# Optimization experiments

Hardware: AMD Instinct MI355X
Metric: run time of the kernel (lower is better)

## Reference

```python
"""Two-layer bidirectional hybrid encoder trunk with parallel head groups.

Each layer is a pre-RMSNorm residual block modulated by a per-sequence conditioning
vector c (adaLN shift / scale / gate). One combined input projection feeds three
parallel token mixers that all read the same modulated input:
  A) LongNet-style dilated sliding-window attention with ALiBi; three (window, dilation)
     branches (128,1), (512,4), (2048,16) merged by their softmax denominators,
  B) PoolFormer-style multi-scale centred mean pooling (windows 2,4,8,16) minus identity,
     per-group linear map and per-channel scale,
  C) NATTEN-style 2-D neighbourhood attention over a (ROWS x 64) token grid with a learned
     2-D relative position bias.
Mixer outputs are concatenated over head groups and sent through one output projection,
then a conditioned SwiGLU FFN follows. A final RMSNorm closes the trunk.

Inputs: x (BATCH, SEQ, D_MODEL), c (BATCH, D_MODEL), per-layer stacked weights.
Output: (BATCH, SEQ, D_MODEL).
"""
import jax, jax.numpy as jnp
from jax import lax
import numpy as np

D_MODEL = 1024
BATCH = 8
SEQ = 4096
DEPTH = 2

HEAD_DIM = 64
N_HEADS_A = 6
N_HEADS_C = 6
WIDTH_A = N_HEADS_A * HEAD_DIM
WIDTH_C = N_HEADS_C * HEAD_DIM
WIDTH_B = D_MODEL - WIDTH_A - WIDTH_C
POOL_WINDOWS = (2, 4, 8, 16)
N_POOL_GROUPS = len(POOL_WINDOWS)
POOL_GROUP_DIM = WIDTH_B // N_POOL_GROUPS
DILATED_CONFIGS = ((128, 1), (512, 4), (2048, 16))
GRID_W = 64
NA_ROWS_MAX = 8
NA_COLS = 16
D_FF = -(-(8 * D_MODEL) // (3 * 256)) * 256
PROJ_WIDTH = 3 * WIDTH_A + WIDTH_B + 3 * WIDTH_C
EPS = 1e-6
NEG = -1e30


def rmsnorm(x, g):
    xf = x.astype(jnp.float32)
    y = xf * lax.rsqrt(jnp.mean(xf * xf, axis=-1, keepdims=True) + EPS)
    return (y * g.astype(jnp.float32)).astype(x.dtype)


def to_heads(a, n_heads):
    b, s, _ = a.shape
    return a.reshape(b, s, n_heads, HEAD_DIM).transpose(0, 2, 1, 3)


def from_heads(a):
    b, h, s, d = a.shape
    return a.transpose(0, 2, 1, 3).reshape(b, s, h * d)


def dilated_window_branch(q, k, v, slopes, window, dil):
    """Bidirectional dilated window: query t attends to t + j*dil, |j| <= window/(2*dil).
    Positions are regrouped by t mod dil so the pattern becomes a banded window of
    +-half positions inside each residue subsequence, evaluated on 3-block bands.
    Returns normalised output (B,H,S,hd) and log-sum-exp (B,H,S), both float32."""
    B, H, S, hd = q.shape
    half = window // (2 * dil)
    blk = half
    chunk = dil * blk
    L = -(-S // chunk) * chunk
    n = L // dil
    nb = n // blk

    def prep(a):
        a = jnp.pad(a, ((0, 0), (0, 0), (0, L - S), (0, 0)))
        a = a.reshape(B, H, n, dil, hd).transpose(0, 1, 3, 2, 4)
        return a.reshape(B, H, dil, nb, blk, hd)

    def band(a):
        z = jnp.zeros_like(a[:, :, :, :1])
        prev = jnp.concatenate([z, a[:, :, :, :-1]], axis=3)
        nxt = jnp.concatenate([a[:, :, :, 1:], z], axis=3)
        return jnp.concatenate([prev, a, nxt], axis=4)

    qb = prep(q)
    kn = band(prep(k))
    vn = band(prep(v))

    qi = jnp.arange(nb)[:, None] * blk + jnp.arange(blk)[None, :]
    ki = (jnp.arange(nb)[:, None] - 1) * blk + jnp.arange(3 * blk)[None, :]
    rel = ki[:, None, :] - qi[:, :, None]
    kpos = ki[None] * dil + jnp.arange(dil)[:, None, None]
    kvalid = (ki >= 0)[None] & (kpos < S)
    allowed = (jnp.abs(rel) <= half)[None] & kvalid[:, :, None, :]
    dist = (jnp.abs(rel) * dil).astype(jnp.float32)

    s = jnp.einsum('bhrnqd,bhrnkd->bhrnqk', qb, kn,
                   preferred_element_type=jnp.float32) * (hd ** -0.5)
    s = s - slopes[None, :, None, None, None, None] * dist[None, None, None]
    s = jnp.where(allowed[None, None], s, NEG)
    m = jnp.max(s, axis=-1, keepdims=True)
    p = jnp.exp(s - m)
    den = jnp.sum(p, axis=-1)
    o = jnp.einsum('bhrnqk,bhrnkd->bhrnqd', p.astype(v.dtype), vn,
                   preferred_element_type=jnp.float32) / den[..., None]
    lse = m[..., 0] + jnp.log(den)
    o = o.reshape(B, H, dil, n, hd).transpose(0, 1, 3, 2, 4).reshape(B, H, L, hd)[:, :, :S]
    lse = lse.reshape(B, H, dil, n).transpose(0, 1, 3, 2).reshape(B, H, L)[:, :, :S]
    return o, lse


def dilated_mixture_attention(q, k, v):
    """LongNet mixture of dilations: branch outputs weighted by their softmax denominators."""
    n_h = q.shape[1]
    slopes = 2.0 ** (-8.0 * (jnp.arange(n_h, dtype=jnp.float32) + 1.0) / n_h)
    outs, lses = [], []
    for window, dil in DILATED_CONFIGS:
        o, lse = dilated_window_branch(q, k, v, slopes, window, dil)
        outs.append(o)
        lses.append(lse)
    w = jax.nn.softmax(jnp.stack(lses, axis=0), axis=0)
    return jnp.sum(w[..., None] * jnp.stack(outs, axis=0), axis=0)


def neighbourhood_attention(q, k, v, rpb):
    """2-D neighbourhood attention on the (ROWS, GRID_W) grid; window min(8,ROWS) x 16,
    clamped inside the grid; key/value rows gathered per query row; rpb (H, 15, 31)."""
    B, H, S, hd = q.shape
    R = S // GRID_W
    wr = min(NA_ROWS_MAX, R)
    q = q.reshape(B, H, R, GRID_W, hd)
    k = k.reshape(B, H, R, GRID_W, hd)
    v = v.reshape(B, H, R, GRID_W, hd)
    rows = jnp.arange(R)
    rstart = jnp.clip(rows - wr // 2, 0, R - wr)
    krow = rstart[:, None] + jnp.arange(wr)[None, :]
    kg = k[:, :, krow]
    vg = v[:, :, krow]
    cols = jnp.arange(GRID_W)
    cstart = jnp.clip(cols - NA_COLS // 2, 0, GRID_W - NA_COLS)
    col_in = (cols[None, :] >= cstart[:, None]) & (cols[None, :] < cstart[:, None] + NA_COLS)
    s = jnp.einsum('bhrqd,bhrikd->bhrqik', q, kg,
                   preferred_element_type=jnp.float32) * (hd ** -0.5)
    dr = krow - rows[:, None] + (NA_ROWS_MAX - 1)
    dc = jnp.clip(cols[None, :] - cols[:, None] + NA_COLS - 1, 0, 2 * NA_COLS - 2)
    bias = rpb[:, dr[:, None, :, None], dc[None, :, None, :]]
    s = s + bias[None].astype(jnp.float32)
    s = jnp.where(col_in[:, None, :], s, NEG)
    p = jax.nn.softmax(s, axis=(-2, -1))
    o = jnp.einsum('bhrqik,bhrikd->bhrqd', p.astype(v.dtype), vg,
                   preferred_element_type=jnp.float32)
    return o.reshape(B, H, S, hd)


def multiscale_pool(u, w_pool, pool_scale):
    """Centred mean pooling (valid positions only) minus identity, per-group linear, per-channel scale.
    u: (B,S,WIDTH_B); w_pool: (G,gd,gd); pool_scale: (WIDTH_B,)."""
    B, S, _ = u.shape
    uf = u.astype(jnp.float32)
    csum = jnp.concatenate([jnp.zeros((B, 1, WIDTH_B), jnp.float32), jnp.cumsum(uf, axis=1)], axis=1)
    t = jnp.arange(S)
    outs = []
    for g, w in enumerate(POOL_WINDOWS):
        lo = jnp.clip(t - w // 2, 0, S - 1)
        hi = jnp.clip(t + w // 2 - 1, 0, S - 1)
        seg = csum[:, :, g * POOL_GROUP_DIM:(g + 1) * POOL_GROUP_DIM]
        tot = seg[:, hi + 1] - seg[:, lo]
        cnt = (hi - lo + 1).astype(jnp.float32)
        outs.append(tot / cnt[None, :, None])
    pooled = jnp.concatenate(outs, axis=-1) - uf
    pooled = pooled.reshape(B, S, N_POOL_GROUPS, POOL_GROUP_DIM)
    y = jnp.einsum('bsgc,gcd->bsgd', pooled, w_pool.astype(jnp.float32)).reshape(B, S, WIDTH_B)
    return y * pool_scale.astype(jnp.float32)


def setup_inputs(seed: int = 0) -> dict:
    key = jax.random.key(seed)
    ks = jax.random.split(key, 16)
    f32 = jnp.float32
    nrm = lambda k, shape, sc: jax.random.normal(k, shape, f32) * sc
    return {
        "x": nrm(ks[0], (BATCH, SEQ, D_MODEL), 1.0),
        "c": nrm(ks[1], (BATCH, D_MODEL), 1.0),
        "w_ada": nrm(ks[2], (DEPTH, D_MODEL, 6 * D_MODEL), D_MODEL ** -0.5),
        "b_ada": nrm(ks[3], (DEPTH, 6 * D_MODEL), 0.02),
        "norm_mix": 1.0 + nrm(ks[4], (DEPTH, D_MODEL), 0.05),
        "w_in": nrm(ks[5], (DEPTH, D_MODEL, PROJ_WIDTH), D_MODEL ** -0.5),
        "norm_a_out": 1.0 + nrm(ks[6], (DEPTH, WIDTH_A), 0.05),
        "norm_c_out": 1.0 + nrm(ks[7], (DEPTH, WIDTH_C), 0.05),
        "w_pool": nrm(ks[8], (DEPTH, N_POOL_GROUPS, POOL_GROUP_DIM, POOL_GROUP_DIM), POOL_GROUP_DIM ** -0.5),
        "pool_scale": 1.0 + nrm(ks[9], (DEPTH, WIDTH_B), 0.1),
        "rpb": nrm(ks[10], (DEPTH, N_HEADS_C, 2 * NA_ROWS_MAX - 1, 2 * NA_COLS - 1), 0.1),
        "w_out": nrm(ks[11], (DEPTH, D_MODEL, D_MODEL), D_MODEL ** -0.5),
        "norm_ffn": 1.0 + nrm(ks[12], (DEPTH, D_MODEL), 0.05),
        "w_ffn_in": nrm(ks[13], (DEPTH, D_MODEL, 2 * D_FF), D_MODEL ** -0.5),
        "w_ffn_out": nrm(ks[14], (DEPTH, D_FF, D_MODEL), D_FF ** -0.5),
        "norm_final": 1.0 + nrm(ks[15], (D_MODEL,), 0.05),
    }


def reference(x, c, w_ada, b_ada, norm_mix, w_in, norm_a_out, norm_c_out, w_pool,
              pool_scale, rpb, w_out, norm_ffn, w_ffn_in, w_ffn_out, norm_final):
    dt = x.dtype
    c_act = jax.nn.silu(c)
    splits = np.cumsum([WIDTH_A, WIDTH_A, WIDTH_A, WIDTH_B, WIDTH_C, WIDTH_C]).tolist()
    for l in range(DEPTH):
        mod = c_act @ w_ada[l] + b_ada[l]
        sh1, sc1, g1, sh2, sc2, g2 = jnp.split(mod, 6, axis=-1)

        h = rmsnorm(x, norm_mix[l]) * (1.0 + sc1[:, None]) + sh1[:, None]
        z = h @ w_in[l]
        qa, ka, va, ub, qc, kc, vc = jnp.split(z, splits, axis=-1)

        oa = dilated_mixture_attention(to_heads(qa, N_HEADS_A), to_heads(ka, N_HEADS_A),
                                       to_heads(va, N_HEADS_A))
        oa = rmsnorm(from_heads(oa), norm_a_out[l]).astype(dt)
        ob = multiscale_pool(ub, w_pool[l], pool_scale[l]).astype(dt)
        oc = neighbourhood_attention(to_heads(qc, N_HEADS_C), to_heads(kc, N_HEADS_C),
                                     to_heads(vc, N_HEADS_C), rpb[l])
        oc = rmsnorm(from_heads(oc), norm_c_out[l]).astype(dt)

        mix = jnp.concatenate([oa, ob, oc], axis=-1) @ w_out[l]
        x = x + g1[:, None] * mix

        h2 = rmsnorm(x, norm_ffn[l]) * (1.0 + sc2[:, None]) + sh2[:, None]
        gate, up = jnp.split(h2 @ w_ffn_in[l], 2, axis=-1)
        ffn = (jax.nn.silu(gate) * up) @ w_ffn_out[l]
        x = x + g2[:, None] * ffn
    return rmsnorm(x, norm_final)
```

## Files before the change

kernel.hip:

```cpp
#include <hip/hip_runtime.h>
#include <hip/hip_cooperative_groups.h>
#include <cstdio>
#include <cstdint>
namespace cg = cooperative_groups;
#ifndef MK_PER_PHASE
#define MK_PER_PHASE 0
#endif
namespace pg8 {
#define PG8_LAS __attribute__((address_space(3)))
typedef unsigned short bf16_t;
typedef short bf16x8 __attribute__((ext_vector_type(8)));
typedef float f32x4 __attribute__((ext_vector_type(4)));
typedef unsigned u32x4 __attribute__((ext_vector_type(4)));
constexpr int BM = 256, BK = 64, HALF = 128, HTB = HALF * BK * 2  , STAGE_BYTES = 8 * HTB, NXCD = 8, WGM = 8;

__host__ __device__ __forceinline__ int lds_byte(int r, int c) { const int st = (r >> 4) * 2 + (c >> 5), rr = r & 15, cc = c & 31, ob = rr * 64 + cc * 2; return st * 1024 + (ob ^ (((ob >> 9) & 1) << 5)); }
__host__ __device__ __forceinline__ void stage_rc(int b, int& R, int& C) { const int st = b / 1024, sb = b % 1024, swz = sb ^ (((sb >> 9) & 1) << 5); R = (st >> 1) * 16 + swz / 64; C = (st & 1) * 32 + (swz % 64) / 2; }
__host__ __device__ __forceinline__ int perm32(int rho) { const int n = rho >> 4, i = rho & 15; return 8 * (i >> 2) + 4 * n + (i & 3); }

struct Unit { int pm, pn; };
struct Gemm { const bf16_t* A; const bf16_t* Bt; int M, N, K; };

struct StaticOrder {
    int nM, nN, nwg, G, c;
// ... 197 lines not shown
#undef PG8_SB
#undef PG8_STAGE
#undef PG8_LDA
#undef PG8_LDB
#undef PG8_MMA
#undef PG8_WAIT_V
#undef PG8_WAIT_L
#undef PG8_BAR
#undef PG8_SCHED
}
}

#define LAS __attribute__((address_space(3)))
typedef unsigned short bf16_t;
typedef short bf16x8 __attribute__((ext_vector_type(8)));
typedef short s16x4 __attribute__((ext_vector_type(4)));
typedef float f32x4 __attribute__((ext_vector_type(4)));
typedef float f32x16 __attribute__((ext_vector_type(16)));
typedef unsigned u32x4 __attribute__((ext_vector_type(4)));
typedef unsigned u32x2 __attribute__((ext_vector_type(2)));

constexpr int NWAVES = 8, NTHR = 512;
constexpr int NB = 8, SEQ = 4096, DM = 1024, MTOK = NB * SEQ, PW = 2560, FF = 2816, NLAYER = 2;
constexpr int LDS_BYTES = 147456;
constexpr float EPS = 1e-6f, LOG2E = 1.4426950408889634f, LN2 = 0.6931471805599453f;
constexpr size_t MiB = 1u << 20;
constexpr size_t WS_MOD = 0;
constexpr size_t WS_BAR = 512 * 1024;
constexpr size_t WS_W = 1 * MiB, W_LAYER = 24 * MiB;
constexpr size_t W_IN = 0, W_OUT = 5 * MiB, W_FI = 7 * MiB, W_FO = 18 * MiB;
constexpr size_t WS_H = 49 * MiB;
constexpr size_t WS_Z = 113 * MiB;
constexpr size_t ZSEG = (size_t)48 * 4096 * 64;
constexpr size_t WS_MIX = 273 * MiB;
constexpr size_t WS_ACT = 113 * MiB;
constexpr size_t WS_OBR = 337 * MiB, OBR_STRIDE = 24 * MiB;
constexpr size_t WS_LSE = 433 * MiB;
constexpr size_t WS_X = 440 * MiB;
constexpr size_t WS_END = 504 * MiB;
static_assert(WS_ACT + (size_t)MTOK * FF * 2 <= WS_OBR && WS_Z + (size_t)MTOK * PW * 2 <= WS_MIX && W_FO + (size_t)DM * FF * 2 <= W_LAYER, "ws map");

__device__ __forceinline__ float wave_sum(float v) {
#pragma unroll
    for (int o = 1; o < 64; o <<= 1) v += __shfl_xor(v, o);
    return v;
}
__device__ __forceinline__ unsigned f2bf(float f) { unsigned u = __builtin_bit_cast(unsigned, f); return (u + 0x7fffu + ((u >> 16) & 1u)) >> 16; }
// ... 112 lines not shown
#pragma unroll
        for (int j = 0; j < 2; ++j) { const int col = 8 * lane + 512 * j;
            float gg[8], aa[8], bb[8];
#pragma unroll
            for (int q = 0; q < 2; ++q) { const f32x4 gv = *(const f32x4*)(g + col + 4 * q);
                f32x4 scv = (f32x4){0.f, 0.f, 0.f, 0.f}, shv = scv;
                if (!FINAL) { scv = *(const f32x4*)(sc + (size_t)b * 6144 + col + 4 * q); shv = *(const f32x4*)(sh + (size_t)b * 6144 + col + 4 * q); }
#pragma unroll
                for (int e = 0; e < 4; ++e) { gg[4 * q + e] = gv[e]; aa[4 * q + e] = 1.0f + scv[e]; bb[4 * q + e] = shv[e]; } }
#pragma unroll
            for (int r = 0; r < NR; ++r) {
                float y[8];
#pragma unroll
                for (int e = 0; e < 4; ++e) { const unsigned w = raw[r][j][e]; y[2 * e] = bf_lo(w) * rstd[r] * gg[2 * e]; y[2 * e + 1] = bf_hi(w) * rstd[r] * gg[2 * e + 1]; }
                if (!FINAL) {
#pragma unroll
                    for (int e = 0; e < 8; ++e) y[e] = y[e] * aa[e] + bb[e]; }
                if (FINAL) { float* o = outF + (size_t)(m + r) * DM + col; *(f32x4*)o = (f32x4){y[0], y[1], y[2], y[3]}; *(f32x4*)(o + 4) = (f32x4){y[4], y[5], y[6], y[7]}; }
                else { u32x4 w; w.x = pk2(y[0], y[1]); w.y = pk2(y[2], y[3]); w.z = pk2(y[4], y[5]); w.w = pk2(y[6], y[7]); *(u32x4*)(H + (size_t)(m + r) * DM + col) = w; } } }
#pragma unroll
        for (int r = 0; r < NR; ++r) { raw[r][0] = nxt[r][0]; raw[r][1] = nxt[r][1]; }
    }
}
__device__ __forceinline__ void pool_phase(const Args& a, int l, LAS unsigned char* lds, int tid) {
    const bf16_t* UB = (const bf16_t*)(a.ws + WS_Z) + 6 * ZSEG; bf16_t* MIX = (bf16_t*)(a.ws + WS_MIX);
    constexpr int PLP = 528, WTP = 144;
    LAS bf16_t* us = (LAS bf16_t*)lds;
    LAS unsigned char* plb = lds + 40960;
    LAS unsigned char* wt = lds + 40960 + 64 * PLP;
    static_assert(40960 + 64 * PLP + 256 * WTP <= 131072, "pool LDS map");
    const int G = gridDim.x; int unit = blockIdx.x;
    if (unit >= 512) return;
    const int c = tid & 255, g = c >> 6, th = tid >> 8, hw = 1 << g;
    const int wave = tid >> 6, lane = tid & 63, r = lane & 31, hh = lane >> 5, mg = wave & 3, mt = wave >> 2;
    { const float* wp = a.w_pool + (size_t)l * 4 * 4096;
      for (int i = tid; i < 4 * 4096; i += NTHR) { const int gg = i >> 12, cc = (i >> 6) & 63, dd = i & 63; *(LAS bf16_t*)(wt + (gg * 64 + dd) * WTP + cc * 2) = (bf16_t)f2bf(wp[i]); } }
    const float psc0 = a.pool_scale[l * 256 + mg * 64 + r], psc1 = a.pool_scale[l * 256 + mg * 64 + 32 + r];
    u32x4 pre[5];
#define POOL_LOAD(unit_) do { const int b_ = (unit_) >> 6, t0_ = ((unit_) & 63) * 64; _Pragma("unroll") for (int i_ = 0; i_ < 5; ++i_) { const int q_ = tid + NTHR * i_, rr_ = q_ >> 5, ch_ = q_ & 31, t_ = t0_ - 8 + rr_; \
        pre[i_] = (u32x4){0u, 0u, 0u, 0u}; if (t_ >= 0 && t_ < SEQ) pre[i_] = *(const u32x4*)(UB + (size_t)(b_ * SEQ + t_) * 256 + ch_ * 8); } } while (0)
    POOL_LOAD(unit);
#define US(row_) __builtin_bit_cast(float, (unsigned)us[(row_) * 256 + c] << 16)
    for (; unit < 512; unit += G) {
        const int b = unit >> 6, t0 = (unit & 63) * 64;
        __syncthreads();
#pragma unroll
        for (int i = 0; i < 5; ++i) { const int q = tid + NTHR * i, rr = q >> 5, ch = q & 31; *(LAS u32x4*)(us + rr * 256 + ch * 8) = pre[i]; }
        __syncthreads();
        if (unit + G < 512) POOL_LOAD(unit + G);
        { const int tt0 = th * 32; float s = 0.f;
          for (int q = tt0 + 8 - hw; q <= tt0 + 8 + hw - 1; ++q) s += US(q);
          for (int tt = tt0; tt < tt0 + 32; tt += 4) {
              float av[4], bv[4], cv[4], ic[4];
#pragma unroll
              for (int e = 0; e < 4; ++e) { av[e] = US(tt + e + 8 + hw); bv[e] = US(tt + e + 8 - hw); cv[e] = US(tt + e + 8);
                  const int t = t0 + tt + e; int lo = t - hw; if (lo < 0) lo = 0; int hi = t + hw - 1; if (hi > SEQ - 1) hi = SEQ - 1; ic[e] = __builtin_amdgcn_rcpf((float)(hi - lo + 1)); }
#pragma unroll
              for (int e = 0; e < 4; ++e) { *(LAS bf16_t*)(plb + (tt + e) * PLP + c * 2) = (bf16_t)f2bf(s * ic[e] - cv[e]); s += av[e] - bv[e]; } } }
        __syncthreads();
        {
          const LAS unsigned char* ap = plb + (32 * mt + r) * PLP + (mg * 64 + 8 * hh) * 2;
          const LAS unsigned char* bp = wt + (mg * 64 + r) * WTP + (8 * hh) * 2;
          f32x16 y0, y1;
#pragma unroll
          for (int i = 0; i < 16; ++i) { y0[i] = 0.f; y1[i] = 0.f; }
#pragma unroll
          for (int s4 = 0; s4 < 4; ++s4) { const bf16x8 af = *(const LAS bf16x8*)(ap + 32 * s4), b0 = *(const LAS bf16x8*)(bp + 32 * s4), b1 = *(const LAS bf16x8*)(bp + 32 * WTP + 32 * s4);
              y0 = __builtin_amdgcn_mfma_f32_32x32x16_bf16(af, b0, y0, 0, 0, 0); y1 = __builtin_amdgcn_mfma_f32_32x32x16_bf16(af, b1, y1, 0, 0, 0); }
          bf16_t* op = MIX + (size_t)(b * SEQ + t0 + 32 * mt + 4 * hh) * DM + 384 + mg * 64 + r;
#pragma unroll
          for (int i = 0; i < 16; ++i) { const int tk = (i & 3) + 8 * (i >> 2); op[(size_t)tk * DM] = (bf16_t)f2bf(y0[i] * psc0); op[(size_t)tk * DM + 32] = (bf16_t)f2bf(y1[i] * psc1); } }
    }
#undef US
#undef POOL_LOAD
    __syncthreads();
}

constexpr int VP = 144;
constexpr int KT_OFF = 0, VT_OFF = 384 * VP, RPB_OFF = 2 * 384 * VP;
static_assert(RPB_OFF + 6 * 15 * 31 * 4 <= 131072, "attention LDS map");
struct PassDesc { int mode, b, h, ls, res, i0, r0, sub; };
#define D_KRLO(d_) rstart_of((d_).r0)
#define D_KRHI(d_) (rstart_of((d_).r0 + 3) + 7)
__device__ __forceinline__ int rstart_of(int r) { int s = r - 4; return s < 0 ? 0 : (s > 56 ? 56 : s); }
__device__ __forceinline__ s16x4 vtr(const LAS unsigned char* p) { return __builtin_bit_cast(s16x4, __builtin_amdgcn_ds_read_tr16_b64_v4i16((LAS s16x4*)p)); }
constexpr int NA_UNITS = 48 * 3 * 16, NC_UNITS = 48 * 16;

__device__ __forceinline__ void get_pass(int s, int nA, PassDesc& d) {
    const int x = blockIdx.x & 7, li = blockIdx.x >> 3, G = gridDim.x; const bool xa = (G == 256);
    d.mode = 0; d.b = 0; d.h = 0; d.ls = 0; d.res = 0; d.i0 = 0; d.r0 = 0; d.sub = 0;
    if (s < nA) { const int ia = xa ? li + 32 * s : (int)blockIdx.x + s * G, bh = (xa ? 6 * x : 0) + ia / 48, u = ia % 48, br = u >> 4, q = u & 15; d.mode = 0; d.b = bh / 6; d.h = bh % 6; d.ls = 2 * br;
        const int cpr = 16 >> d.ls;
        d.res = q / cpr; d.i0 = (q % cpr) * 256; }
    else { const int c = s - nA, ic = xa ? li + 32 * (c >> 1) : (int)blockIdx.x + (c >> 1) * G, bh = (xa ? 6 * x : 0) + ic / 16, quad = ic & 15; d.mode = 1; d.b = bh / 6; d.h = bh % 6; d.sub = c & 1; d.r0 = 4 * quad; }
}
__device__ __forceinline__ int pass_qtok(const PassDesc& d, int wave, int lane) {
    const int r = lane & 31;
    return d.mode == 0 ? (((d.i0 + 32 * wave + r) << d.ls) + d.res) : ((d.r0 + 2 * (wave >> 2) + (r >> 4)) * 64 + 16 * (wave & 3) + (r & 15));
}
__device__ __forceinline__ void attn_load_kv(const PassDesc& d, const bf16_t* Z, int tid, u32x4 (&kr)[6], u32x4 (&vr)[6]) {
    const bf16_t* Kb = Z + (size_t)(d.mode == 0 ? 1 : 4) * ZSEG + (size_t)(d.b * 6 + d.h) * SEQ * 64;
    const int n = SEQ >> d.ls;
#pragma unroll
    for (int i = 0; i < 6; ++i) { const int q = tid + NTHR * i, row = q >> 3, ch = q & 7; int tok;
        if (d.mode == 0) { int j = d.i0 - 64 + row; j = j < 0 ? 0 : (j > n - 1 ? n - 1 : j); tok = (j << d.ls) + d.res; }
        else { const int krhi_ = D_KRHI(d); int kr_ = D_KRLO(d) + 6 * d.sub + (row >> 6); kr_ = kr_ > krhi_ ? krhi_ : kr_; tok = kr_ * 64 + (row & 63); }
        const bf16_t* p = Kb + tok * 64 + ch * 8; kr[i] = *(const u32x4*)p; vr[i] = *(const u32x4*)(p + ZSEG); }
}
__device__ __forceinline__ void attn_load_q(const PassDesc& d, const bf16_t* Z, int wave, int lane, bf16x8 (&qf)[4]) {
    const bf16_t* qp = Z + (size_t)(d.mode == 0 ? 0 : 3) * ZSEG + ((size_t)(d.b * 6 + d.h) * SEQ + pass_qtok(d, wave, lane)) * 64 + 8 * (lane >> 5);
#pragma unroll
    for (int s = 0; s < 4; ++s) qf[s] = *(const bf16x8*)(qp + 16 * s);
}
__device__ __forceinline__ void attn_stage(LAS unsigned char* lds, int tid, const u32x4 (&kr)[6], const u32x4 (&vr)[6]) {
#pragma unroll
    for (int i = 0; i < 6; ++i) { const int q = tid + NTHR * i, row = q >> 3, ch = q & 7;
        *(LAS u32x4*)(lds + KT_OFF + row * VP + ch * 16) = kr[i]; *(LAS u32x4*)(lds + VT_OFF + row * VP + ch * 16) = vr[i]; }
}

template <int MODE>
__device__ __forceinline__ void attn_compute(const PassDesc& d, LAS unsigned char* lds, const LAS float* rpbl, const bf16x8 (&qf)[4], float& m, float& l, f32x16& o0, f32x16& o1, int wave, int lane) {
    const int r = lane & 31, hh = lane >> 5;
    const int n = SEQ >> d.ls, qi = d.i0 + 32 * wave + r;
    const float slope2 = exp2f(-8.0f * (float)(d.h + 1) / 6.0f) * LOG2E * (float)(1 << d.ls);
    const int pair = wave >> 2, g = wave & 3, rq = d.r0 + 2 * pair + (r >> 4), cq = 16 * g + (r & 15);
    int cstart = cq - 8; cstart = cstart < 0 ? 0 : (cstart > 48 ? 48 : cstart);
    const int rs = rstart_of(rq), kc0 = (g == 0) ? 0 : (g == 1 ? 8 : (g == 2 ? 24 : 32));
    const int wlo = rstart_of(d.r0 + 2 * pair), whi = rstart_of(d.r0 + 2 * pair + 1) + 7;
    constexpr int NST = (MODE == 0) ? 5 : 6;
    int s_lo = NST, s_hi = 0;
#pragma unroll
    for (int st = 0; st < NST; ++st) { bool act;
        if (MODE == 0) { const int jb_ = d.i0 - 64 + 32 * (wave + st); act = !(jb_ + 31 < 0 || jb_ >= n); }
        else { const int kr_ = D_KRLO(d) + 6 * d.sub + st; act = !(kr_ > D_KRHI(d) || kr_ < wlo || kr_ > whi); }
        if (act) { s_lo = st < s_lo ? st : s_lo; s_hi = st + 1; } }
    if (s_lo >= s_hi) return;
#define ATT_ROWBASE(st_) ((MODE == 0) ? 32 * (wave + (st_)) : 64 * (st_) + kc0)
#define ATT_QK(dst_, st_) do { const LAS unsigned char* kp_ = lds + KT_OFF + (ATT_ROWBASE(st_) + r) * VP + 16 * hh; bf16x8 kf_[4]; \
        _Pragma("unroll") for (int s_ = 0; s_ < 4; ++s_) kf_[s_] = *(const LAS bf16x8*)(kp_ + 32 * s_); \
        _Pragma("unroll") for (int i_ = 0; i_ < 16; ++i_) dst_[i_] = 0.f; \
        _Pragma("unroll") for (int s_ = 0; s_ < 4; ++s_) dst_ = __builtin_amdgcn_mfma_f32_32x32x16_bf16(kf_[s_], qf[s_], dst_, 0, 0, 0); } while (0)
    f32x16 sa; ATT_QK(sa, s_lo);
#pragma unroll 1
    for (int st = s_lo; st < s_hi; ++st) {
        const int rowbase = ATT_ROWBASE(st), jb = d.i0 - 64 + rowbase, krow = D_KRLO(d) + 6 * d.sub + st;
        f32x16 sn = sa;
        if (st + 1 < s_hi) ATT_QK(sn, st + 1);
        float sv[16]; float mloc = -1e30f;
        typedef float f32x2 __attribute__((ext_vector_type(2)));
        if (MODE == 0) {
            const float rel0 = (float)(jb + 4 * hh - qi);
            const float lo = fmaxf(-64.0f, (float)(-qi)), hi = fminf(64.0f, (float)(n - 1 - qi)), mid = 0.5f * (lo + hi), hwid = 0.5f * (hi - lo);
            const f32x2 r2 = (f32x2){rel0, rel0}, m2 = (f32x2){rel0 - mid, rel0 - mid}, ns2 = (f32x2){-slope2, -slope2};
#pragma unroll
            for (int i = 0; i < 16; i += 2) { const f32x2 c2 = (f32x2){(float)((i & 3) + 8 * (i >> 2)), (float)(((i + 1) & 3) + 8 * ((i + 1) >> 2))};
                const f32x2 rel = r2 + c2, rc = m2 + c2; const f32x2 ar = (f32x2){__builtin_fabsf(rel.x), __builtin_fabsf(rel.y)};
                const f32x2 s2 = ar * ns2 + (f32x2){sa[i], sa[i + 1]};
                sv[i] = (__builtin_fabsf(rc.x) <= hwid) ? s2.x : -1e30f; sv[i + 1] = (__builtin_fabsf(rc.y) <= hwid) ? s2.y : -1e30f; }
        } else {
            const LAS float* bp = rpbl + (d.h * 15 + (krow - rq + 7)) * 31 + (kc0 + 4 * hh - cq + 15);
            float bias[16];
#pragma unroll
            for (int i = 0; i < 16; ++i) bias[i] = bp[(i & 3) + 8 * (i >> 2)];
            const bool rok = (krow >= rs) && (krow <= rs + 7); const float cm = rok ? (float)(cstart - kc0 - 4 * hh) + 7.5f : 1e9f;
#pragma unroll
            for (int i = 0; i < 16; ++i) { const float ci = (float)((i & 3) + 8 * (i >> 2)); const float s = sa[i] + bias[i]; sv[i] = (__builtin_fabsf(ci - cm) <= 7.5f) ? s : -1e30f; }
        }
#pragma unroll
        for (int i = 0; i < 16; ++i) mloc = fmaxf(mloc, sv[i]);
        mloc = fmaxf(mloc, __shfl_xor(mloc, 32));
        const float mn = fmaxf(m, mloc), alpha = __builtin_amdgcn_exp2f(m - mn); m = mn;
        float ps = 0.f;
#pragma unroll
        for (int i = 0; i < 16; ++i) { sv[i] = __builtin_amdgcn_exp2f(sv[i] - mn); ps += sv[i]; }
        l = l * alpha + ps;
#pragma unroll
        for (int i = 0; i < 16; ++i) { o0[i] *= alpha; o1[i] *= alpha; }
        bf16x8 pb[2];
#pragma unroll
        for (int s2 = 0; s2 < 2; ++s2) { u32x4 w; w.x = pg8::cvt_pk_bf16(sv[8 * s2 + 0], sv[8 * s2 + 1]); w.y = pg8::cvt_pk_bf16(sv[8 * s2 + 2], sv[8 * s2 + 3]);
            w.z = pg8::cvt_pk_bf16(sv[8 * s2 + 4], sv[8 * s2 + 5]); w.w = pg8::cvt_pk_bf16(sv[8 * s2 + 6], sv[8 * s2 + 7]); pb[s2] = __builtin_bit_cast(bf16x8, w); }
        { const LAS unsigned char* vb = lds + VT_OFF + (rowbase + 4 * hh + ((lane & 15) >> 2)) * VP + (16 * (r >> 4) + 4 * (lane & 3)) * 2;
#pragma unroll
          for (int s2 = 0; s2 < 2; ++s2) {
              const s16x4 a00 = vtr(vb + (16 * s2) * VP), a01 = vtr(vb + (16 * s2 + 8) * VP), a10 = vtr(vb + (16 * s2) * VP + 64), a11 = vtr(vb + (16 * s2 + 8) * VP + 64);
              const bf16x8 A0 = (bf16x8){a00[0], a00[1], a00[2], a00[3], a01[0], a01[1], a01[2], a01[3]}, A1 = (bf16x8){a10[0], a10[1], a10[2], a10[3], a11[0], a11[1], a11[2], a11[3]};
              o0 = __builtin_amdgcn_mfma_f32_32x32x16_bf16(A0, pb[s2], o0, 0, 0, 0);
              o1 = __builtin_amdgcn_mfma_f32_32x32x16_bf16(A1, pb[s2], o1, 0, 0, 0); } }
        sa = sn;
    }
#undef ATT_QK
#undef ATT_ROWBASE
}
__device__ __forceinline__ void attn_final(const Args& a, const PassDesc& d, float m, float l, const f32x16& o0, const f32x16& o1, int wave, int lane) {
    const int hh = lane >> 5, tq = pass_qtok(d, wave, lane);
    const float lt = l + __shfl_xor(l, 32), inv = 1.0f / lt;
    const int slot = d.mode == 0 ? (d.ls >> 1) : 3;
    bf16_t* op = (bf16_t*)(a.ws + WS_OBR + (size_t)slot * OBR_STRIDE) + ((size_t)d.b * SEQ + tq) * 384 + d.h * 64 + 4 * hh;
#pragma unroll
    for (int g4 = 0; g4 < 4; ++g4) {
        u32x2 w0, w1; w0.x = pk2(o0[4 * g4] * inv, o0[4 * g4 + 1] * inv); w0.y = pk2(o0[4 * g4 + 2] * inv, o0[4 * g4 + 3] * inv);
        w1.x = pk2(o1[4 * g4] * inv, o1[4 * g4 + 1] * inv); w1.y = pk2(o1[4 * g4 + 2] * inv, o1[4 * g4 + 3] * inv);
        *(u32x2*)(op + 8 * g4) = w0; *(u32x2*)(op + 32 + 8 * g4) = w1; }
    if (d.mode == 0 && hh == 0) ((float*)(a.ws + WS_LSE))[((size_t)(d.ls >> 1) * MTOK + (size_t)d.b * SEQ + tq) * 6 + d.h] = (m + __log2f(lt)) * LN2;
}

__device__ __forceinline__ void phase_mix(const Args& a, int l, LAS unsigned char* lds, int tid, int lane, int wave) {
    pool_phase(a, l, lds, tid);
    LAS float* rpbl = (LAS float*)(lds + RPB_OFF);
    for (int i = tid; i < 6 * 15 * 31; i += NTHR) rpbl[i] = a.rpb[(size_t)l * 2790 + i] * LOG2E;
    const bf16_t* Z = (const bf16_t*)(a.ws + WS_Z);
    const int G = gridDim.x, bx = blockIdx.x;
    const int nA = (G == 256) ? 9 : (bx < NA_UNITS ? (NA_UNITS - bx + G - 1) / G : 0), nC = (G == 256) ? 3 : (bx < NC_UNITS ? (NC_UNITS - bx + G - 1) / G : 0), npass = nA + 2 * nC;
    PassDesc cur, nxt; u32x4 kr[6], vr[6]; bf16x8 qc[4];
    float m = -1e30f, lsum = 0.f; f32x16 o0, o1;
#pragma unroll
    for (int i = 0; i < 16; ++i) { o0[i] = 0.f; o1[i] = 0.f; }
    get_pass(0, nA, cur); nxt = cur;
    if (npass > 0) { attn_load_kv(cur, Z, tid, kr, vr); attn_load_q(cur, Z, wave, lane, qc); }
#pragma unroll 1
    for (int s = 0; s < npass; ++s) {
        __syncthreads();
        attn_stage(lds, tid, kr, vr);
        __syncthreads();
        asm volatile("" : "+v"(qc[0]), "+v"(qc[1]), "+v"(qc[2]), "+v"(qc[3]));
        if (s + 1 < npass) { get_pass(s + 1, nA, nxt); attn_load_kv(nxt, Z, tid, kr, vr); }
        if (cur.mode == 0 || cur.sub == 0) { m = -1e30f; lsum = 0.f;
#pragma unroll
            for (int i = 0; i < 16; ++i) { o0[i] = 0.f; o1[i] = 0.f; } }
        if (cur.mode == 0) attn_compute<0>(cur, lds, rpbl, qc, m, lsum, o0, o1, wave, lane);
        else attn_compute<1>(cur, lds, rpbl, qc, m, lsum, o0, o1, wave, lane);
        if (s + 1 < npass) attn_load_q(nxt, Z, wave, lane, qc);
        if (cur.mode == 0 || cur.sub == 1) attn_final(a, cur, m, lsum, o0, o1, wave, lane);
        cur = nxt;
    }
    __syncthreads();
}

__device__ __forceinline__ void phase_combine(const Args& a, int l, int lane, int gw, int NGW) {
    const bf16_t* __restrict__ OB = (const bf16_t*)(a.ws + WS_OBR); const float* __restrict__ LSE = (const float*)(a.ws + WS_LSE); bf16_t* __restrict__ MIX = (bf16_t*)(a.ws + WS_MIX);
    const float* ga = a.norm_a_out + l * 384; const float* gc = a.norm_c_out + l * 384;
    constexpr size_t OS = OBR_STRIDE / 2;
    constexpr int NT = 4;
    for (int tok0 = NT * gw; tok0 < MTOK; tok0 += NT * NGW) {
        unsigned w[NT][3][4]; float ls[NT][3][3];
#pragma unroll
        for (int t = 0; t < NT; ++t)
#pragma unroll
            for (int i = 0; i < 3; ++i) { const size_t tok = tok0 + t; const int p = lane + 64 * i, hd = 2 * i + (lane >> 5);
#pragma unroll
                for (int br = 0; br < 4; ++br) w[t][i][br] = *(const unsigned*)(OB + br * OS + tok * 384 + 2 * p);
#pragma unroll
                for (int br = 0; br < 3; ++br) ls[t][i][br] = LSE[((size_t)br * MTOK + tok) * 6 + hd]; }
#pragma unroll
        for (int t = 0; t < NT; ++t) { const size_t tok = tok0 + t;
// ... 74 lines not shown
            xb_add(&bar[XB_XGEN(b.x)], 1u);
            asm volatile("s_waitcnt vmcnt(0)" ::: "memory");
        } else {
            XB_SPIN(xb_ld(&bar[XB_XGEN(b.x)]) == gen, bar);
            __builtin_amdgcn_fence(__ATOMIC_ACQUIRE, "agent");
            asm volatile("s_waitcnt vmcnt(0)" ::: "memory");
        }
    }
    __syncthreads();
}
#ifndef PH_MASK
#define PH_MASK 0x3ff
#endif
#ifndef REP_MASK
#define REP_MASK 0
#endif
constexpr unsigned REPM = REP_MASK;
constexpr unsigned PHM = PH_MASK;
constexpr int N_PHASES = 18;
__global__ void __launch_bounds__(NTHR, 2) fwd_mega(Args a) {
    extern __shared__ __attribute__((aligned(16))) unsigned char lds_raw[];
    LAS unsigned char* lds = (LAS unsigned char*)lds_raw;
    const int n_it = (a.ph_hi - a.ph_lo) * (REPM ? 2 : 1);
    volatile LAS unsigned* xst = (volatile LAS unsigned*)(lds + 131072);
    if (threadIdx.x < 2) xst[threadIdx.x] = 0u;
    __syncthreads();
    if (a.ph_lo < 0) cg::this_grid().sync();
    const XcdBarrier xbar = xcd_barrier_post((unsigned*)(a.ws + WS_BAR), xst);
    for (int it = 0; it < n_it; ++it) {
        const int ph = a.ph_lo + (REPM ? (it >> 1) : it);
        if (REPM && (it & 1) && !((ph >= 1 && ph < N_PHASES - 1 && ((REPM >> ((ph - 1) & 7)) & 1u)) || (ph == 0 && (REPM & 0x100u)))) continue;
        const bool dummy = REPM && (it & 1);
        if (it > 0) xcd_barrier(xbar);
        int tid = threadIdx.x; asm volatile("" : "+v"(tid));
        const int lane = tid & 63, wave = __builtin_amdgcn_readfirstlane(tid >> 6);
        const int gw = blockIdx.x * NWAVES + wave, NGW = gridDim.x * NWAVES;
        if (ph == 0) { if (PHM & 1) phase_p0(a, lds, tid, lane, wave); continue; }
        if (ph == N_PHASES - 1) { if (PHM & 2) norm_rows_bf<true>((const bf16_t*)(a.ws + WS_X), a.norm_final, nullptr, nullptr, nullptr, a.out, gw, NGW, lane); continue; }
        const int l = (ph - 1) >> 3, k = (ph - 1) & 7;
        const float* modl = (const float*)(a.ws + WS_MOD) + (size_t)l * NB * 6144;
        bf16_t* H = (bf16_t*)(a.ws + WS_H); bf16_t* Z = (bf16_t*)(a.ws + WS_Z); bf16_t* MIX = (bf16_t*)(a.ws + WS_MIX); bf16_t* ACT = (bf16_t*)(a.ws + WS_ACT);
        const unsigned char* wl = a.ws + WS_W + (size_t)l * W_LAYER;
        bf16_t* XS = (bf16_t*)(a.ws + WS_X);
        if (k == 0) { if (PHM & 4) { if (l == 0) norm_rows<false>(a.x, a.norm_mix + l * DM, modl + 1024, modl, H, nullptr, gw, NGW, lane);
                                         else norm_rows_bf<false>(XS, a.norm_mix + l * DM, modl + 1024, modl, H, nullptr, gw, NGW, lane); } }
        else if (k == 1) { if (PHM & 8) { pg8::Gemm g{H, (const bf16_t*)(wl + W_IN), MTOK, PW, DM}; pg8::StaticOrder S; S.init(MTOK, PW, gridDim.x, blockIdx.x);
            pg8::EpiZH E{Z}; pg8::gemm_phase<pg8::EpiZH, pg8::StaticOrder, true, true>(lds, g, S, E, tid); } }
// ... 42 lines not shown
```

Measured before the change: 2.017 ms.

## Stage Q in LDS, pair key tiles per softmax step, use LDS-only barriers

The attention loop now processes two key tiles per online-softmax update, which halves the rescale and reduction overhead and exposes more MFMA parallelism. Q fragments are written to a new LDS region so the next pass's Q can be prefetched from global memory right after staging. __syncthreads in the pool and attention phases is replaced by a barrier that waits only on LDS counters, so outstanding global prefetches are not drained at each barrier. LDS use grows to 160 KiB and the XCD barrier state moves to the new offset, which adds register pressure from the doubled score tiles and leaves no LDS headroom.

After: 2.014 ms. About the same (-0.1%).

```diff
diff --git a/kernel.hip b/kernel.hip
--- a/kernel.hip
+++ b/kernel.hip
@@ -243,7 +243,8 @@
 
 constexpr int NWAVES = 8, NTHR = 512;
 constexpr int NB = 8, SEQ = 4096, DM = 1024, MTOK = NB * SEQ, PW = 2560, FF = 2816, NLAYER = 2;
-constexpr int LDS_BYTES = 147456;
+constexpr int LDS_BYTES = 163840;
+constexpr int LDS_XB_OFF = 159744;
 constexpr float EPS = 1e-6f, LOG2E = 1.4426950408889634f, LN2 = 0.6931471805599453f;
 constexpr size_t MiB = 1u << 20;
 constexpr size_t WS_MOD = 0;
@@ -402,6 +403,7 @@
         for (int r = 0; r < NR; ++r) { raw[r][0] = nxt[r][0]; raw[r][1] = nxt[r][1]; }
     }
 }
+#define LDS_BARRIER() asm volatile("s_waitcnt lgkmcnt(0)\n\ts_barrier" ::: "memory")
 __device__ __forceinline__ void pool_phase(const Args& a, int l, LAS unsigned char* lds, int tid) {
     const bf16_t* UB = (const bf16_t*)(a.ws + WS_Z) + 6 * ZSEG; bf16_t* MIX = (bf16_t*)(a.ws + WS_MIX);
     constexpr int PLP = 528, WTP = 144;
@@ -423,10 +425,10 @@
 #define US(row_) __builtin_bit_cast(float, (unsigned)us[(row_) * 256 + c] << 16)
     for (; unit < 512; unit += G) {
         const int b = unit >> 6, t0 = (unit & 63) * 64;
-        __syncthreads();
+        LDS_BARRIER();
 #pragma unroll
         for (int i = 0; i < 5; ++i) { const int q = tid + NTHR * i, rr = q >> 5, ch = q & 31; *(LAS u32x4*)(us + rr * 256 + ch * 8) = pre[i]; }
-        __syncthreads();
+        LDS_BARRIER();
         if (unit + G < 512) POOL_LOAD(unit + G);
         { const int tt0 = th * 32; float s = 0.f;
           for (int q = tt0 + 8 - hw; q <= tt0 + 8 + hw - 1; ++q) s += US(q);
@@ -437,7 +439,7 @@
                   const int t = t0 + tt + e; int lo = t - hw; if (lo < 0) lo = 0; int hi = t + hw - 1; if (hi > SEQ - 1) hi = SEQ - 1; ic[e] = __builtin_amdgcn_rcpf((float)(hi - lo + 1)); }
 #pragma unroll
               for (int e = 0; e < 4; ++e) { *(LAS bf16_t*)(plb + (tt + e) * PLP + c * 2) = (bf16_t)f2bf(s * ic[e] - cv[e]); s += av[e] - bv[e]; } } }
-        __syncthreads();
+        LDS_BARRIER();
         {
           const LAS unsigned char* ap = plb + (32 * mt + r) * PLP + (mg * 64 + 8 * hh) * 2;
           const LAS unsigned char* bp = wt + (mg * 64 + r) * WTP + (8 * hh) * 2;
@@ -457,8 +459,8 @@
 }
 
 constexpr int VP = 144;
-constexpr int KT_OFF = 0, VT_OFF = 384 * VP, RPB_OFF = 2 * 384 * VP;
-static_assert(RPB_OFF + 6 * 15 * 31 * 4 <= 131072, "attention LDS map");
+constexpr int KT_OFF = 0, VT_OFF = 384 * VP, RPB_OFF = 2 * 384 * VP, QT_OFF = 121856;
+static_assert(RPB_OFF + 6 * 15 * 31 * 4 <= QT_OFF && QT_OFF + 256 * VP <= LDS_XB_OFF, "attention LDS map");
 struct PassDesc { int mode, b, h, ls, res, i0, r0, sub; };
 #define D_KRLO(d_) rstart_of((d_).r0)
 #define D_KRHI(d_) (rstart_of((d_).r0 + 3) + 7)
@@ -481,8 +483,9 @@
 __device__ __forceinline__ void attn_load_kv(const PassDesc& d, const bf16_t* Z, int tid, u32x4 (&kr)[6], u32x4 (&vr)[6]) {
     const bf16_t* Kb = Z + (size_t)(d.mode == 0 ? 1 : 4) * ZSEG + (size_t)(d.b * 6 + d.h) * SEQ * 64;
     const int n = SEQ >> d.ls;
-#pragma unroll
-    for (int i = 0; i < 6; ++i) { const int q = tid + NTHR * i, row = q >> 3, ch = q & 7; int tok;
+    int tq_ = tid; asm volatile("" : "+v"(tq_));
+#pragma unroll
+    for (int i = 0; i < 6; ++i) { const int q = tq_ + NTHR * i, row = q >> 3, ch = q & 7; int tok;
         if (d.mode == 0) { int j = d.i0 - 64 + row; j = j < 0 ? 0 : (j > n - 1 ? n - 1 : j); tok = (j << d.ls) + d.res; }
         else { const int krhi_ = D_KRHI(d); int kr_ = D_KRLO(d) + 6 * d.sub + (row >> 6); kr_ = kr_ > krhi_ ? krhi_ : kr_; tok = kr_ * 64 + (row & 63); }
         const bf16_t* p = Kb + tok * 64 + ch * 8; kr[i] = *(const u32x4*)p; vr[i] = *(const u32x4*)(p + ZSEG); }
@@ -492,85 +495,106 @@
 #pragma unroll
     for (int s = 0; s < 4; ++s) qf[s] = *(const bf16x8*)(qp + 16 * s);
 }
-__device__ __forceinline__ void attn_stage(LAS unsigned char* lds, int tid, const u32x4 (&kr)[6], const u32x4 (&vr)[6]) {
-#pragma unroll
-    for (int i = 0; i < 6; ++i) { const int q = tid + NTHR * i, row = q >> 3, ch = q & 7;
+__device__ __forceinline__ void attn_stage(LAS unsigned char* lds, int tid, const u32x4 (&kr)[6], const u32x4 (&vr)[6], const bf16x8 (&qf)[4]) {
+    { const int wave_ = tid >> 6, lane_ = tid & 63; LAS unsigned char* qp_ = lds + QT_OFF + (32 * wave_ + (lane_ & 31)) * VP + 16 * (lane_ >> 5);
+#pragma unroll
+      for (int s_ = 0; s_ < 4; ++s_) *(LAS bf16x8*)(qp_ + 32 * s_) = qf[s_]; }
+    int ts_ = tid; asm volatile("" : "+v"(ts_));
+#pragma unroll
+    for (int i = 0; i < 6; ++i) { const int q = ts_ + NTHR * i, row = q >> 3, ch = q & 7;
         *(LAS u32x4*)(lds + KT_OFF + row * VP + ch * 16) = kr[i]; *(LAS u32x4*)(lds + VT_OFF + row * VP + ch * 16) = vr[i]; }
 }
 
+struct AttnLane { int r, hh, n, qi, rq, cq, cstart, rs, kc0; float slope2, mid, hwid; };
+
+template <int MODE, int NT>
+__device__ __forceinline__ void attn_step(const PassDesc& d, const AttnLane& L, LAS unsigned char* lds, const LAS float* rpbl, float& m, float& l, f32x16& o0, f32x16& o1, int wave, int lane, int st) {
+    typedef float f32x2 __attribute__((ext_vector_type(2)));
+    const int r = L.r, hh = L.hh;
+    int rowbase[NT], jb[NT], krow[NT];
+#pragma unroll
+    for (int t = 0; t < NT; ++t) { rowbase[t] = (MODE == 0) ? 32 * (wave + st + t) : 64 * (st + t) + L.kc0; jb[t] = d.i0 - 64 + rowbase[t]; krow[t] = D_KRLO(d) + 6 * d.sub + st + t; }
+    f32x16 sa[NT];
+#pragma unroll
+    for (int t = 0; t < NT; ++t) { const LAS unsigned char* kp = lds + KT_OFF + (rowbase[t] + r) * VP + 16 * hh; const LAS unsigned char* qp = lds + QT_OFF + (32 * wave + r) * VP + 16 * hh; bf16x8 kf[4], qf[4];
+#pragma unroll
+        for (int s = 0; s < 4; ++s) { kf[s] = *(const LAS bf16x8*)(kp + 32 * s); qf[s] = *(const LAS bf16x8*)(qp + 32 * s); }
+#pragma unroll
+        for (int i = 0; i < 16; ++i) sa[t][i] = 0.f;
+#pragma unroll
+        for (int s = 0; s < 4; ++s) sa[t] = __builtin_amdgcn_mfma_f32_32x32x16_bf16(kf[s], qf[s], sa[t], 0, 0, 0);
+        __builtin_amdgcn_sched_barrier(0); }
+    float mloc = -1e30f;
+#pragma unroll
+    for (int t = 0; t < NT; ++t) {
+        if (MODE == 0) {
+            const float rel0 = (float)(jb[t] + 4 * hh - L.qi);
+            const f32x2 r2 = (f32x2){rel0, rel0}, m2 = (f32x2){rel0 - L.mid, rel0 - L.mid}, ns2 = (f32x2){-L.slope2, -L.slope2};
+#pragma unroll
+            for (int i = 0; i < 16; i += 2) { const f32x2 c2 = (f32x2){(float)((i & 3) + 8 * (i >> 2)), (float)(((i + 1) & 3) + 8 * ((i + 1) >> 2))};
+                const f32x2 rel = r2 + c2, rc = m2 + c2; const f32x2 ar = (f32x2){__builtin_fabsf(rel.x), __builtin_fabsf(rel.y)};
+                const f32x2 s2 = ar * ns2 + (f32x2){sa[t][i], sa[t][i + 1]};
+                sa[t][i] = (__builtin_fabsf(rc.x) <= L.hwid) ? s2.x : -1e30f; sa[t][i + 1] = (__builtin_fabsf(rc.y) <= L.hwid) ? s2.y : -1e30f; }
+        } else {
+            const LAS float* bp = rpbl + (d.h * 15 + (krow[t] - L.rq + 7)) * 31 + (L.kc0 + 4 * hh - L.cq + 15);
+            float bias[16];
+#pragma unroll
+            for (int i = 0; i < 16; ++i) bias[i] = bp[(i & 3) + 8 * (i >> 2)];
+            const bool rok = (krow[t] >= L.rs) && (krow[t] <= L.rs + 7); const float cm = rok ? (float)(L.cstart - L.kc0 - 4 * hh) + 7.5f : 1e9f;
+#pragma unroll
+            for (int i = 0; i < 16; ++i) { const float ci = (float)((i & 3) + 8 * (i >> 2)); const float s = sa[t][i] + bias[i]; sa[t][i] = (__builtin_fabsf(ci - cm) <= 7.5f) ? s : -1e30f; }
+        }
+#pragma unroll
+        for (int i = 0; i < 16; ++i) mloc = fmaxf(mloc, sa[t][i]);
+    }
+    mloc = fmaxf(mloc, __shfl_xor(mloc, 32));
+    const float mn = fmaxf(m, mloc), alpha = __builtin_amdgcn_exp2f(m - mn); m = mn;
+    float ps = 0.f;
+#pragma unroll
+    for (int t = 0; t < NT; ++t)
+#pragma unroll
+        for (int i = 0; i < 16; ++i) { sa[t][i] = __builtin_amdgcn_exp2f(sa[t][i] - mn); ps += sa[t][i]; }
+    l = l * alpha + ps;
+#pragma unroll
+    for (int i = 0; i < 16; ++i) { o0[i] *= alpha; o1[i] *= alpha; }
+#pragma unroll
+    for (int t = 0; t < NT; ++t) {
+        bf16x8 pb[2];
+#pragma unroll
+        for (int s2 = 0; s2 < 2; ++s2) { u32x4 w; w.x = pg8::cvt_pk_bf16(sa[t][8 * s2 + 0], sa[t][8 * s2 + 1]); w.y = pg8::cvt_pk_bf16(sa[t][8 * s2 + 2], sa[t][8 * s2 + 3]);
+            w.z = pg8::cvt_pk_bf16(sa[t][8 * s2 + 4], sa[t][8 * s2 + 5]); w.w = pg8::cvt_pk_bf16(sa[t][8 * s2 + 6], sa[t][8 * s2 + 7]); pb[s2] = __builtin_bit_cast(bf16x8, w); }
+        __builtin_amdgcn_sched_barrier(0);
+        const LAS unsigned char* vb = lds + VT_OFF + (rowbase[t] + 4 * hh + ((lane & 15) >> 2)) * VP + (16 * (r >> 4) + 4 * (lane & 3)) * 2;
+#pragma unroll
+        for (int s2 = 0; s2 < 2; ++s2) {
+            const s16x4 a00 = vtr(vb + (16 * s2) * VP), a01 = vtr(vb + (16 * s2 + 8) * VP), a10 = vtr(vb + (16 * s2) * VP + 64), a11 = vtr(vb + (16 * s2 + 8) * VP + 64);
+            const bf16x8 A0 = (bf16x8){a00[0], a00[1], a00[2], a00[3], a01[0], a01[1], a01[2], a01[3]}, A1 = (bf16x8){a10[0], a10[1], a10[2], a10[3], a11[0], a11[1], a11[2], a11[3]};
+            o0 = __builtin_amdgcn_mfma_f32_32x32x16_bf16(A0, pb[s2], o0, 0, 0, 0);
+            o1 = __builtin_amdgcn_mfma_f32_32x32x16_bf16(A1, pb[s2], o1, 0, 0, 0); } }
+}
+
 template <int MODE>
-__device__ __forceinline__ void attn_compute(const PassDesc& d, LAS unsigned char* lds, const LAS float* rpbl, const bf16x8 (&qf)[4], float& m, float& l, f32x16& o0, f32x16& o1, int wave, int lane) {
-    const int r = lane & 31, hh = lane >> 5;
-    const int n = SEQ >> d.ls, qi = d.i0 + 32 * wave + r;
-    const float slope2 = exp2f(-8.0f * (float)(d.h + 1) / 6.0f) * LOG2E * (float)(1 << d.ls);
-    const int pair = wave >> 2, g = wave & 3, rq = d.r0 + 2 * pair + (r >> 4), cq = 16 * g + (r & 15);
-    int cstart = cq - 8; cstart = cstart < 0 ? 0 : (cstart > 48 ? 48 : cstart);
-    const int rs = rstart_of(rq), kc0 = (g == 0) ? 0 : (g == 1 ? 8 : (g == 2 ? 24 : 32));
+__device__ __forceinline__ void attn_compute(const PassDesc& d, LAS unsigned char* lds, const LAS float* rpbl, float& m, float& l, f32x16& o0, f32x16& o1, int wave, int lane) {
+    AttnLane L; L.r = lane & 31; L.hh = lane >> 5;
+    L.n = SEQ >> d.ls; L.qi = d.i0 + 32 * wave + L.r;
+    L.slope2 = exp2f(-8.0f * (float)(d.h + 1) / 6.0f) * LOG2E * (float)(1 << d.ls);
+    { const float lo = fmaxf(-64.0f, (float)(-L.qi)), hi = fminf(64.0f, (float)(L.n - 1 - L.qi)); L.mid = 0.5f * (lo + hi); L.hwid = 0.5f * (hi - lo); }
+    const int pair = wave >> 2, g = wave & 3; L.rq = d.r0 + 2 * pair + (L.r >> 4); L.cq = 16 * g + (L.r & 15);
+    { int cs = L.cq - 8; L.cstart = cs < 0 ? 0 : (cs > 48 ? 48 : cs); }
+    L.rs = rstart_of(L.rq); L.kc0 = (g == 0) ? 0 : (g == 1 ? 8 : (g == 2 ? 24 : 32));
     const int wlo = rstart_of(d.r0 + 2 * pair), whi = rstart_of(d.r0 + 2 * pair + 1) + 7;
     constexpr int NST = (MODE == 0) ? 5 : 6;
     int s_lo = NST, s_hi = 0;
 #pragma unroll
     for (int st = 0; st < NST; ++st) { bool act;
-        if (MODE == 0) { const int jb_ = d.i0 - 64 + 32 * (wave + st); act = !(jb_ + 31 < 0 || jb_ >= n); }
+        if (MODE == 0) { const int jb_ = d.i0 - 64 + 32 * (wave + st); act = !(jb_ + 31 < 0 || jb_ >= L.n); }
         else { const int kr_ = D_KRLO(d) + 6 * d.sub + st; act = !(kr_ > D_KRHI(d) || kr_ < wlo || kr_ > whi); }
         if (act) { s_lo = st < s_lo ? st : s_lo; s_hi = st + 1; } }
-    if (s_lo >= s_hi) return;
-#define ATT_ROWBASE(st_) ((MODE == 0) ? 32 * (wave + (st_)) : 64 * (st_) + kc0)
-#define ATT_QK(dst_, st_) do { const LAS unsigned char* kp_ = lds + KT_OFF + (ATT_ROWBASE(st_) + r) * VP + 16 * hh; bf16x8 kf_[4]; \
-        _Pragma("unroll") for (int s_ = 0; s_ < 4; ++s_) kf_[s_] = *(const LAS bf16x8*)(kp_ + 32 * s_); \
-        _Pragma("unroll") for (int i_ = 0; i_ < 16; ++i_) dst_[i_] = 0.f; \
-        _Pragma("unroll") for (int s_ = 0; s_ < 4; ++s_) dst_ = __builtin_amdgcn_mfma_f32_32x32x16_bf16(kf_[s_], qf[s_], dst_, 0, 0, 0); } while (0)
-    f32x16 sa; ATT_QK(sa, s_lo);
 #pragma unroll 1
-    for (int st = s_lo; st < s_hi; ++st) {
-        const int rowbase = ATT_ROWBASE(st), jb = d.i0 - 64 + rowbase, krow = D_KRLO(d) + 6 * d.sub + st;
-        f32x16 sn = sa;
-        if (st + 1 < s_hi) ATT_QK(sn, st + 1);
-        float sv[16]; float mloc = -1e30f;
-        typedef float f32x2 __attribute__((ext_vector_type(2)));
-        if (MODE == 0) {
-            const float rel0 = (float)(jb + 4 * hh - qi);
-            const float lo = fmaxf(-64.0f, (float)(-qi)), hi = fminf(64.0f, (float)(n - 1 - qi)), mid = 0.5f * (lo + hi), hwid = 0.5f * (hi - lo);
-            const f32x2 r2 = (f32x2){rel0, rel0}, m2 = (f32x2){rel0 - mid, rel0 - mid}, ns2 = (f32x2){-slope2, -slope2};
-#pragma unroll
-            for (int i = 0; i < 16; i += 2) { const f32x2 c2 = (f32x2){(float)((i & 3) + 8 * (i >> 2)), (float)(((i + 1) & 3) + 8 * ((i + 1) >> 2))};
-                const f32x2 rel = r2 + c2, rc = m2 + c2; const f32x2 ar = (f32x2){__builtin_fabsf(rel.x), __builtin_fabsf(rel.y)};
-                const f32x2 s2 = ar * ns2 + (f32x2){sa[i], sa[i + 1]};
-                sv[i] = (__builtin_fabsf(rc.x) <= hwid) ? s2.x : -1e30f; sv[i + 1] = (__builtin_fabsf(rc.y) <= hwid) ? s2.y : -1e30f; }
-        } else {
-            const LAS float* bp = rpbl + (d.h * 15 + (krow - rq + 7)) * 31 + (kc0 + 4 * hh - cq + 15);
-            float bias[16];
-#pragma unroll
-            for (int i = 0; i < 16; ++i) bias[i] = bp[(i & 3) + 8 * (i >> 2)];
-            const bool rok = (krow >= rs) && (krow <= rs + 7); const float cm = rok ? (float)(cstart - kc0 - 4 * hh) + 7.5f : 1e9f;
-#pragma unroll
-            for (int i = 0; i < 16; ++i) { const float ci = (float)((i & 3) + 8 * (i >> 2)); const float s = sa[i] + bias[i]; sv[i] = (__builtin_fabsf(ci - cm) <= 7.5f) ? s : -1e30f; }
-        }
-#pragma unroll
-        for (int i = 0; i < 16; ++i) mloc = fmaxf(mloc, sv[i]);
-        mloc = fmaxf(mloc, __shfl_xor(mloc, 32));
-        const float mn = fmaxf(m, mloc), alpha = __builtin_amdgcn_exp2f(m - mn); m = mn;
-        float ps = 0.f;
-#pragma unroll
-        for (int i = 0; i < 16; ++i) { sv[i] = __builtin_amdgcn_exp2f(sv[i] - mn); ps += sv[i]; }
-        l = l * alpha + ps;
-#pragma unroll
-        for (int i = 0; i < 16; ++i) { o0[i] *= alpha; o1[i] *= alpha; }
-        bf16x8 pb[2];
-#pragma unroll
-        for (int s2 = 0; s2 < 2; ++s2) { u32x4 w; w.x = pg8::cvt_pk_bf16(sv[8 * s2 + 0], sv[8 * s2 + 1]); w.y = pg8::cvt_pk_bf16(sv[8 * s2 + 2], sv[8 * s2 + 3]);
-            w.z = pg8::cvt_pk_bf16(sv[8 * s2 + 4], sv[8 * s2 + 5]); w.w = pg8::cvt_pk_bf16(sv[8 * s2 + 6], sv[8 * s2 + 7]); pb[s2] = __builtin_bit_cast(bf16x8, w); }
-        { const LAS unsigned char* vb = lds + VT_OFF + (rowbase + 4 * hh + ((lane & 15) >> 2)) * VP + (16 * (r >> 4) + 4 * (lane & 3)) * 2;
-#pragma unroll
-          for (int s2 = 0; s2 < 2; ++s2) {
-              const s16x4 a00 = vtr(vb + (16 * s2) * VP), a01 = vtr(vb + (16 * s2 + 8) * VP), a10 = vtr(vb + (16 * s2) * VP + 64), a11 = vtr(vb + (16 * s2 + 8) * VP + 64);
-              const bf16x8 A0 = (bf16x8){a00[0], a00[1], a00[2], a00[3], a01[0], a01[1], a01[2], a01[3]}, A1 = (bf16x8){a10[0], a10[1], a10[2], a10[3], a11[0], a11[1], a11[2], a11[3]};
-              o0 = __builtin_amdgcn_mfma_f32_32x32x16_bf16(A0, pb[s2], o0, 0, 0, 0);
-              o1 = __builtin_amdgcn_mfma_f32_32x32x16_bf16(A1, pb[s2], o1, 0, 0, 0); } }
-        sa = sn;
-    }
-#undef ATT_QK
-#undef ATT_ROWBASE
+    for (int st = s_lo; st < s_hi; st += 2) {
+        if (st + 1 < s_hi) attn_step<MODE, 2>(d, L, lds, rpbl, m, l, o0, o1, wave, lane, st);
+        else attn_step<MODE, 1>(d, L, lds, rpbl, m, l, o0, o1, wave, lane, st);
+    }
 }
 __device__ __forceinline__ void attn_final(const Args& a, const PassDesc& d, float m, float l, const f32x16& o0, const f32x16& o1, int wave, int lane) {
     const int hh = lane >> 5, tq = pass_qtok(d, wave, lane);
@@ -600,17 +624,15 @@
     if (npass > 0) { attn_load_kv(cur, Z, tid, kr, vr); attn_load_q(cur, Z, wave, lane, qc); }
 #pragma unroll 1
     for (int s = 0; s < npass; ++s) {
-        __syncthreads();
-        attn_stage(lds, tid, kr, vr);
-        __syncthreads();
-        asm volatile("" : "+v"(qc[0]), "+v"(qc[1]), "+v"(qc[2]), "+v"(qc[3]));
-        if (s + 1 < npass) { get_pass(s + 1, nA, nxt); attn_load_kv(nxt, Z, tid, kr, vr); }
+        LDS_BARRIER();
+        attn_stage(lds, tid, kr, vr, qc);
+        LDS_BARRIER();
+        if (s + 1 < npass) { get_pass(s + 1, nA, nxt); attn_load_kv(nxt, Z, tid, kr, vr); attn_load_q(nxt, Z, wave, lane, qc); }
         if (cur.mode == 0 || cur.sub == 0) { m = -1e30f; lsum = 0.f;
 #pragma unroll
             for (int i = 0; i < 16; ++i) { o0[i] = 0.f; o1[i] = 0.f; } }
-        if (cur.mode == 0) attn_compute<0>(cur, lds, rpbl, qc, m, lsum, o0, o1, wave, lane);
-        else attn_compute<1>(cur, lds, rpbl, qc, m, lsum, o0, o1, wave, lane);
-        if (s + 1 < npass) attn_load_q(nxt, Z, wave, lane, qc);
+        if (cur.mode == 0) attn_compute<0>(cur, lds, rpbl, m, lsum, o0, o1, wave, lane);
+        else attn_compute<1>(cur, lds, rpbl, m, lsum, o0, o1, wave, lane);
         if (cur.mode == 0 || cur.sub == 1) attn_final(a, cur, m, lsum, o0, o1, wave, lane);
         cur = nxt;
     }
@@ -731,7 +753,7 @@
     extern __shared__ __attribute__((aligned(16))) unsigned char lds_raw[];
     LAS unsigned char* lds = (LAS unsigned char*)lds_raw;
     const int n_it = (a.ph_hi - a.ph_lo) * (REPM ? 2 : 1);
-    volatile LAS unsigned* xst = (volatile LAS unsigned*)(lds + 131072);
+    volatile LAS unsigned* xst = (volatile LAS unsigned*)(lds + LDS_XB_OFF);
     if (threadIdx.x < 2) xst[threadIdx.x] = 0u;
     __syncthreads();
     if (a.ph_lo < 0) cg::this_grid().sync();
```
